# Performance work log

Measured on AMD Instinct MI355X. Metric: run time of the kernel, lower is better.

## Reference

```python
"""Two-layer conditioned hybrid decoder trunk.

Layer 0 (even): adaLN-modulated RMSNorm, then ONE combined input projection
whose columns are split between a short gated convolution mixer (A, 8 channel
groups of 64) and an HGRN2 gated linear recurrence with state expansion
(B, 4 heads, 128x128 state per head, chunkwise form). The two outputs are
concatenated and sent through ONE output projection, followed by a gated
residual add and an adaLN-modulated squared-ReLU MLP.
Layer 1 (odd): adaLN-modulated RMSNorm, gMLP-style chunked spatial gating
(C, 4 head groups, 128x128 causal position-mixing matrix per group), gated
residual add, squared-ReLU MLP. A final RMSNorm closes the trunk.

Inputs: x (BATCH, SEQ, D_MODEL) float32, c (BATCH, D_MODEL) float32, params.
Output: (BATCH, SEQ, D_MODEL).
"""
import jax, jax.numpy as jnp
from jax import lax
import numpy as np

D_MODEL = 1024
BATCH = 8
SEQ = 4096
DEPTH = 2

N_EVEN = (DEPTH + 1) // 2
N_ODD = DEPTH // 2
EPS = 1e-6
A_WIDTH = D_MODEL // 2
CONV_WIDTH = 3
B_WIDTH = D_MODEL // 2
HG_HEADS = 4
HG_DK = B_WIDTH // HG_HEADS
HG_DV = B_WIDTH // HG_HEADS
HG_CHUNK = 64
IN0_SIZES = (A_WIDTH, A_WIDTH, A_WIDTH, B_WIDTH, B_WIDTH, B_WIDTH, B_WIDTH)
IN0_COLS = sum(IN0_SIZES)
IN0_SPLITS = tuple(int(s) for s in np.cumsum(IN0_SIZES)[:-1])
GM_WIDTH = D_MODEL
GM_GROUPS = 4
GM_CHUNK = 128
D_FF = 4 * D_MODEL


def rmsnorm(x, g):
    xf = x.astype(jnp.float32)
    inv = lax.rsqrt(jnp.mean(xf * xf, axis=-1, keepdims=True) + EPS)
    return (xf * inv).astype(x.dtype) * g


def layernorm(x, g, b):
    xf = x.astype(jnp.float32)
    mu = jnp.mean(xf, axis=-1, keepdims=True)
    xc = xf - mu
    inv = lax.rsqrt(jnp.mean(xc * xc, axis=-1, keepdims=True) + EPS)
    return (xc * inv).astype(x.dtype) * g + b


def ada_modulation(c, w, b):
    m = jnp.einsum('bd,de->be', jax.nn.silu(c), w) + b
    return jnp.split(m[:, None, :], 6, axis=-1)


def short_conv_mixer(gate_b, gate_c, h, w_conv, b_conv):
    z = gate_c * h
    s = z.shape[1]
    zp = jnp.pad(z, ((0, 0), (CONV_WIDTH - 1, 0), (0, 0)))
    conv = b_conv
    for tap in range(CONV_WIDTH):
        conv = conv + zp[:, tap:tap + s, :] * w_conv[tap]
    return gate_b * conv


def hgrn2_mixer(q, f_logit, i, g, lower_bound, gain):
    f32 = jnp.float32
    bsz, s, _ = q.shape
    n_chunks = s // HG_CHUNK
    lb = lower_bound.astype(f32)
    f = lb + (1.0 - lb) * jax.nn.sigmoid(f_logit.astype(f32))
    log_f = jnp.log(f)
    k = 1.0 - f

    def to_chunks(t, d):
        return t.reshape(bsz, n_chunks, HG_CHUNK, HG_HEADS, d).transpose(1, 0, 3, 2, 4)

    qc = to_chunks(q.astype(f32), HG_DK)
    kc = to_chunks(k, HG_DK)
    lfc = to_chunks(log_f, HG_DK)
    vc = to_chunks(i.astype(f32), HG_DV)
    causal = jnp.tril(jnp.ones((HG_CHUNK, HG_CHUNK), dtype=bool))[:, :, None]

    def step(state, inp):
        qb, kb, lfb, vb = inp
        cum = jnp.cumsum(lfb, axis=2)
        o_inter = jnp.einsum('bhck,bhkv->bhcv', qb * jnp.exp(cum), state)
        diff = cum[:, :, :, None, :] - cum[:, :, None, :, :]
        decay = jnp.exp(jnp.where(causal, diff, -jnp.inf))
        scores = jnp.einsum('bhtk,bhtsk,bhsk->bhts', qb, decay, kb)
        o_intra = jnp.einsum('bhts,bhsv->bhtv', scores, vb)
        last = cum[:, :, -1:, :]
        k_dec = kb * jnp.exp(last - cum)
        new_state = (jnp.exp(last[:, :, 0, :])[..., None] * state
                     + jnp.einsum('bhck,bhcv->bhkv', k_dec, vb))
        return new_state, o_inter + o_intra

    s0 = jnp.zeros((bsz, HG_HEADS, HG_DK, HG_DV), f32)
    _, o = lax.scan(step, s0, (qc, kc, lfc, vc))
    o = o.transpose(1, 0, 3, 2, 4).reshape(bsz, s, HG_HEADS, HG_DV)
    o = o * lax.rsqrt(jnp.mean(o * o, axis=-1, keepdims=True) + EPS)
    o = o.reshape(bsz, s, HG_HEADS * HG_DV) * gain.astype(f32) * jax.nn.silu(g.astype(f32))
    return o.astype(q.dtype)


def spatial_gating_mixer(z, ln_g, ln_b, w_s, b_s):
    u, v = jnp.split(z, 2, axis=-1)
    v = layernorm(v, ln_g, ln_b)
    bsz, s, e = v.shape
    vc = v.reshape(bsz, s // GM_CHUNK, GM_CHUNK, GM_GROUPS, e // GM_GROUPS)
    mask = jnp.tril(jnp.ones((GM_CHUNK, GM_CHUNK), dtype=w_s.dtype))
    w = w_s * mask
    mixed = jnp.einsum('gts,bnsgd->bntgd', w, vc) + b_s.T[None, None, :, :, None]
    return u * mixed.reshape(bsz, s, e)


def setup_inputs(seed: int = 0) -> dict:
    key = jax.random.key(seed)
    ks = jax.random.split(key, 24)
    nrm = jax.random.normal
    D = D_MODEL
    inp = {}
    inp["x"] = nrm(ks[0], (BATCH, SEQ, D), jnp.float32)
    inp["c"] = nrm(ks[1], (BATCH, D), jnp.float32)
    inp["ada_w"] = nrm(ks[2], (DEPTH, D, 6 * D), jnp.float32) * D ** -0.5
    inp["ada_b"] = nrm(ks[3], (DEPTH, 6 * D), jnp.float32) * 0.02
    inp["norm_mix_g"] = 1.0 + 0.02 * nrm(ks[4], (DEPTH, D), jnp.float32)
    inp["norm_ffn_g"] = 1.0 + 0.02 * nrm(ks[5], (DEPTH, D), jnp.float32)
    inp["w_in0"] = nrm(ks[6], (N_EVEN, D, IN0_COLS), jnp.float32) * D ** -0.5
    inp["conv_w"] = nrm(ks[7], (N_EVEN, CONV_WIDTH, A_WIDTH), jnp.float32) * CONV_WIDTH ** -0.5
    inp["conv_b"] = 0.02 * nrm(ks[8], (N_EVEN, A_WIDTH), jnp.float32)
    inp["hg_lb"] = 0.5 * nrm(ks[9], (DEPTH + 1, B_WIDTH), jnp.float32)
    inp["hg_gain"] = 1.0 + 0.02 * nrm(ks[10], (N_EVEN, B_WIDTH), jnp.float32)
    inp["w_out0"] = nrm(ks[11], (N_EVEN, A_WIDTH + B_WIDTH, D), jnp.float32) * (A_WIDTH + B_WIDTH) ** -0.5
    inp["w_in1"] = nrm(ks[12], (N_ODD, D, 2 * GM_WIDTH), jnp.float32) * D ** -0.5
    inp["b_in1"] = 0.02 * nrm(ks[13], (N_ODD, 2 * GM_WIDTH), jnp.float32)
    inp["gm_ln_g"] = 1.0 + 0.02 * nrm(ks[14], (N_ODD, GM_WIDTH), jnp.float32)
    inp["gm_ln_b"] = 0.02 * nrm(ks[15], (N_ODD, GM_WIDTH), jnp.float32)
    inp["gm_ws"] = nrm(ks[16], (N_ODD, GM_GROUPS, GM_CHUNK, GM_CHUNK), jnp.float32) * GM_CHUNK ** -0.5
    inp["gm_bs"] = 1.0 + 0.02 * nrm(ks[17], (N_ODD, GM_GROUPS, GM_CHUNK), jnp.float32)
    inp["w_out1"] = nrm(ks[18], (N_ODD, GM_WIDTH, D), jnp.float32) * GM_WIDTH ** -0.5
    inp["w_ff1"] = nrm(ks[19], (DEPTH, D, D_FF), jnp.float32) * D ** -0.5
    inp["w_ff2"] = nrm(ks[20], (DEPTH, D_FF, D), jnp.float32) * D_FF ** -0.5
    inp["final_g"] = 1.0 + 0.02 * nrm(ks[21], (D,), jnp.float32)
    return inp


def reference(x, c, ada_w, ada_b, norm_mix_g, norm_ffn_g, w_in0, conv_w, conv_b,
              hg_lb, hg_gain, w_out0, w_in1, b_in1, gm_ln_g, gm_ln_b, gm_ws, gm_bs,
              w_out1, w_ff1, w_ff2, final_g):
    lower_bounds = jnp.cumsum(jax.nn.softmax(hg_lb.astype(jnp.float32), axis=0), axis=0)
    for layer in range(DEPTH):
        sh1, sc1, g1, sh2, sc2, g2 = ada_modulation(c, ada_w[layer], ada_b[layer])
        h = rmsnorm(x, norm_mix_g[layer]) * (1.0 + sc1) + sh1
        j = layer // 2
        if layer % 2 == 0:
            p = jnp.einsum('bsd,de->bse', h, w_in0[j])
            a_b, a_c, a_h, b_q, b_f, b_i, b_g = jnp.split(p, IN0_SPLITS, axis=-1)
            y_a = short_conv_mixer(a_b, a_c, a_h, conv_w[j], conv_b[j])
            y_b = hgrn2_mixer(b_q, b_f, b_i, b_g, lower_bounds[layer], hg_gain[j])
            y = jnp.einsum('bse,ed->bsd', jnp.concatenate([y_a, y_b], axis=-1), w_out0[j])
        else:
            z = jax.nn.gelu(jnp.einsum('bsd,de->bse', h, w_in1[j]) + b_in1[j])
            y = spatial_gating_mixer(z, gm_ln_g[j], gm_ln_b[j], gm_ws[j], gm_bs[j])
            y = jnp.einsum('bse,ed->bsd', y, w_out1[j])
        x = x + g1 * y
        h = rmsnorm(x, norm_ffn_g[layer]) * (1.0 + sc2) + sh2
        hid = jnp.square(jax.nn.relu(jnp.einsum('bsd,df->bsf', h, w_ff1[layer])))
        x = x + g2 * jnp.einsum('bsf,fd->bsd', hid, w_ff2[layer])
    return rmsnorm(x, final_g)
```

## Files before the change

### kernel.hip

```cpp
#include <hip/hip_runtime.h>
#include <hip/hip_cooperative_groups.h>
#include <cstdio>
#include <cstdint>
namespace cg = cooperative_groups;
namespace pg8 {
#define PG8_LAS __attribute__((address_space(3)))
typedef unsigned short bf16_t;
typedef short bf16x8 __attribute__((ext_vector_type(8)));
typedef float f32x4 __attribute__((ext_vector_type(4)));
typedef unsigned u32x4 __attribute__((ext_vector_type(4)));
constexpr int BM = 256, BK = 64, HALF = 128, HTB = HALF * BK * 2  , STAGE_BYTES = 8 * HTB, NXCD = 8, WGM = 8;

__host__ __device__ __forceinline__ int lds_byte(int r, int c) { const int st = (r >> 4) * 2 + (c >> 5), rr = r & 15, cc = c & 31, ob = rr * 64 + cc * 2; return st * 1024 + (ob ^ (((ob >> 9) & 1) << 5)); }
__host__ __device__ __forceinline__ void stage_rc(int b, int& R, int& C) { const int st = b / 1024, sb = b % 1024, swz = sb ^ (((sb >> 9) & 1) << 5); R = (st >> 1) * 16 + swz / 64; C = (st & 1) * 32 + (swz % 64) / 2; }
__host__ __device__ __forceinline__ int perm32(int rho) { const int n = rho >> 4, i = rho & 15; return 8 * (i >> 2) + 4 * n + (i & 3); }

struct Unit { int pm, pn; };
struct Gemm { const bf16_t* A; const bf16_t* Bt; int M, N, K; };

struct StaticOrder {
    int nM, nN, nwg, G, c;
    __host__ __device__ void init(int M, int N, int G_, int c_) { nM = M / BM; nN = N / BM; nwg = nM * nN; G = G_; c = c_; }
    __host__ __device__ bool next(int i, Unit& u) const {
        const long L = (long)i * G + c; if (L >= nwg) return false;
        int wgid = (int)L; { const int q = nwg / NXCD, r = nwg % NXCD, xcd = wgid % NXCD, off = wgid / NXCD; wgid = (xcd < r ? xcd * (q + 1) : r * (q + 1) + (xcd - r) * q) + off; }
        const int nig = WGM * nN, gid = wgid / nig, fm = gid * WGM, gsz = (nM - fm) < WGM ? (nM - fm) : WGM;
        u.pm = fm + ((wgid % nig) % gsz); u.pn = (wgid % nig) / gsz; return true;
    }
    __device__ __forceinline__ void a_ready(const Unit&) const {}
    __device__ __forceinline__ void done(const Unit&) const {}
};

__device__ __forceinline__ unsigned cvt_pk_bf16(float lo, float hi) { unsigned r; asm volatile("v_cvt_pk_bf16_f32 %0, %1, %2" : "=v"(r) : "v"(lo), "v"(hi)); return r; }
typedef float f32x2 __attribute__((ext_vector_type(2)));
__device__ __forceinline__ float gelu_tanh(float x) {
    const float u = 0.7978845608f * (x + 0.044715f * x * x * x);
    const float e = __builtin_amdgcn_exp2f(-2.0f * 1.4426950408889634f * u);
    return x * __builtin_amdgcn_rcpf(1.0f + e);
}
template <int ACT> struct EpiBf16 {
    static constexpr bool PERM = true, AFTER_DRAIN = false;
    bf16_t* O; int ldc; const float* bias;
    __device__ __forceinline__ void operator()(const f32x4 (&acc)[2][2][4][2], const Unit& u, int wr, int wc, int fr, int fq) const {
        const int row0 = u.pm * BM + wr * 64 + fr; const int col0 = u.pn * BM + wc * 32 + 8 * fq;
        f32x4 bv[2][2];
#pragma unroll
        for (int bj = 0; bj < 2; ++bj)
#pragma unroll
            for (int n = 0; n < 2; ++n) bv[bj][n] = bias ? *(const f32x4*)(bias + col0 + bj * HALF + 4 * n) : (f32x4){0.f, 0.f, 0.f, 0.f};
#pragma unroll
        for (int ai = 0; ai < 2; ++ai)
#pragma unroll
            for (int m = 0; m < 4; ++m) { bf16_t* rowp = O + (size_t)(row0 + ai * HALF + m * 16) * ldc + col0;
#pragma unroll
                for (int bj = 0; bj < 2; ++bj) { f32x4 v0 = acc[ai][bj][m][0] + bv[bj][0], v1 = acc[ai][bj][m][1] + bv[bj][1];
                    if (ACT == 1) {
#pragma unroll
                        for (int i = 0; i < 4; ++i) { v0[i] = gelu_tanh(v0[i]); v1[i] = gelu_tanh(v1[i]); } }
                    if (ACT == 2) {
#pragma unroll
                        for (int i = 0; i < 4; ++i) { const float a = fmaxf(v0[i], 0.f), b = fmaxf(v1[i], 0.f); v0[i] = a * a; v1[i] = b * b; } }
                    u32x4 w; w.x = cvt_pk_bf16(v0[0], v0[1]); w.y = cvt_pk_bf16(v0[2], v0[3]); w.z = cvt_pk_bf16(v1[0], v1[1]); w.w = cvt_pk_bf16(v1[2], v1[3]);
                    *(u32x4*)(rowp + bj * HALF) = w; } }
    }
};
struct EpiResGate {
    static constexpr bool PERM = false, AFTER_DRAIN = false;
    const float* base; float* out; const float* gate;
    __device__ __forceinline__ void operator()(const f32x4 (&acc)[2][2][4][2], const Unit& u, int wr, int wc, int fr, int fq) const {
        const int row0 = u.pm * BM + wr * 64 + fr; const int col0 = u.pn * BM + wc * 32 + 4 * fq; const int b = u.pm >> 4;
        f32x4 gv[2][2];
#pragma unroll
        for (int bj = 0; bj < 2; ++bj)
#pragma unroll
            for (int n = 0; n < 2; ++n) gv[bj][n] = *(const f32x4*)(gate + (size_t)b * 6144 + col0 + bj * HALF + n * 16);
#pragma unroll
        for (int ai = 0; ai < 2; ++ai) {
            f32x4 bs[4][2][2];
#pragma unroll
            for (int m = 0; m < 4; ++m) { const size_t off = (size_t)(row0 + ai * HALF + m * 16) * 1024 + col0;
#pragma unroll
                for (int bj = 0; bj < 2; ++bj)
#pragma unroll
                    for (int n = 0; n < 2; ++n) bs[m][bj][n] = *(const f32x4*)(base + off + bj * HALF + n * 16); }
#pragma unroll
            for (int m = 0; m < 4; ++m) { const size_t off = (size_t)(row0 + ai * HALF + m * 16) * 1024 + col0;
#pragma unroll
                for (int bj = 0; bj < 2; ++bj)
#pragma unroll
                    for (int n = 0; n < 2; ++n) *(f32x4*)(out + off + bj * HALF + n * 16) = bs[m][bj][n] + gv[bj][n] * acc[ai][bj][m][n]; }
            asm volatile("" ::: "memory"); }
    }
};
template <bool BASE_F32> struct EpiResGateBf {
    static constexpr bool PERM = true, AFTER_DRAIN = false;
    const void* base; bf16_t* out; const float* gate;
    __device__ __forceinline__ void operator()(const f32x4 (&acc)[2][2][4][2], const Unit& u, int wr, int wc, int fr, int fq) const {
        const int row0 = u.pm * BM + wr * 64 + fr; const int col0 = u.pn * BM + wc * 32 + 8 * fq; const int b = u.pm >> 4;
        f32x4 gv[2][2];
#pragma unroll
        for (int bj = 0; bj < 2; ++bj)
#pragma unroll
            for (int n = 0; n < 2; ++n) gv[bj][n] = *(const f32x4*)(gate + (size_t)b * 6144 + col0 + bj * HALF + 4 * n);
#pragma unroll
        for (int ai = 0; ai < 2; ++ai) {
            f32x4 bs[4][2][2];
#pragma unroll
            for (int m = 0; m < 4; ++m) { const size_t off = (size_t)(row0 + ai * HALF + m * 16) * 1024 + col0;
#pragma unroll
                for (int bj = 0; bj < 2; ++bj) {
                    if (BASE_F32) { bs[m][bj][0] = *(const f32x4*)((const float*)base + off + bj * HALF); bs[m][bj][1] = *(const f32x4*)((const float*)base + off + bj * HALF + 4); }
                    else { const u32x4 w = *(const u32x4*)((const bf16_t*)base + off + bj * HALF);
                        bs[m][bj][0] = (f32x4){__builtin_bit_cast(float, w.x << 16), __builtin_bit_cast(float, w.x & 0xffff0000u), __builtin_bit_cast(float, w.y << 16), __builtin_bit_cast(float, w.y & 0xffff0000u)};
                        bs[m][bj][1] = (f32x4){__builtin_bit_cast(float, w.z << 16), __builtin_bit_cast(float, w.z & 0xffff0000u), __builtin_bit_cast(float, w.w << 16), __builtin_bit_cast(float, w.w & 0xffff0000u)}; } } }
#pragma unroll
            for (int m = 0; m < 4; ++m) { const size_t off = (size_t)(row0 + ai * HALF + m * 16) * 1024 + col0;
// ... 76 lines not shown
            PG8_WAIT_V(8); PG8_WAIT_L(0); PG8_BAR; PG8_MMA(1, 0, At, B0); PG8_MMA(1, 1, At, B1); PG8_BAR; PG8_SCHED;
            } else {
            PG8_LDB(B0, 0, 0); PG8_SCHED; PG8_LDA(At, 0, 0); PG8_STAGE(PG8_SA(1, 1), a1 + hstep, voffA);
            PG8_WAIT_L(8); PG8_BAR; PG8_WAIT_L(0); PG8_MMA(0, 0, At, B0); PG8_BAR; PG8_SCHED;
            PG8_LDB(B1, 0, 1); PG8_STAGE(PG8_SB(0, 0), b2, voffB);
            PG8_BAR; PG8_WAIT_L(0); PG8_MMA(0, 1, At, B1); PG8_BAR;
            PG8_LDA(At, 0, 1); PG8_STAGE(PG8_SA(0, 0), a2, voffA);
            PG8_BAR; PG8_WAIT_L(0); PG8_MMA(1, 0, At, B0); PG8_BAR; PG8_SCHED;
            PG8_STAGE(PG8_SB(0, 1), b2 + hstep, voffB);
            PG8_WAIT_V(6); PG8_BAR; PG8_MMA(1, 1, At, B1); PG8_BAR;
            PG8_LDB(B0, 1, 0); PG8_SCHED; PG8_LDA(At, 1, 0); PG8_STAGE(PG8_SA(0, 1), a2 + hstep, voffA);
            PG8_WAIT_L(8); PG8_BAR; PG8_WAIT_L(0); PG8_MMA(0, 0, At, B0); PG8_BAR; PG8_SCHED;
            PG8_LDB(B1, 1, 1); PG8_STAGE(PG8_SB(1, 0), b3, voffB);
            PG8_BAR; PG8_WAIT_L(0); PG8_MMA(0, 1, At, B1); PG8_BAR;
            PG8_LDA(At, 1, 1); PG8_STAGE(PG8_SA(1, 0), a3, voffA);
            PG8_BAR; PG8_WAIT_L(0); PG8_MMA(1, 0, At, B0); PG8_BAR; PG8_SCHED;
            PG8_STAGE(PG8_SB(1, 1), b3 + hstep, voffB);
            PG8_WAIT_V(6); PG8_BAR; PG8_MMA(1, 1, At, B1); PG8_BAR;
            }
        }
        if constexpr (ALIGN_EPI) { if (wr == 0) PG8_BAR; }
        if constexpr (!Epi::AFTER_DRAIN) { E(acc, cur, wr, wc, fr, fq); S.done(cur); }
        if (!has_next) break;
#pragma unroll
        for (int a = 0; a < 2; ++a)
#pragma unroll
            for (int b = 0; b < 2; ++b)
#pragma unroll
                for (int m = 0; m < 4; ++m)
#pragma unroll
                    for (int n = 0; n < 2; ++n) acc[a][b][m][n] = (f32x4){0.f, 0.f, 0.f, 0.f};
        cur = nxt; cA = nA; cB = nB; ++ui;
        if constexpr (ALIGN_EPI) { if (wr == 1) PG8_BAR; }
    }
    PG8_WAIT_V(0);
    if constexpr (!ALIGN_EPI) { if (wr == 0) PG8_BAR; }
    PG8_BAR;
    if constexpr (Epi::AFTER_DRAIN) { E.fused(acc, cur, wr, wc, fr, fq, lds, wid, lane); S.done(cur); }
#undef PG8_SA
#undef PG8_SB
#undef PG8_STAGE
#undef PG8_LDA
#undef PG8_LDB
#undef PG8_MMA
#undef PG8_WAIT_V
#undef PG8_WAIT_L
#undef PG8_BAR
#undef PG8_SCHED
}
}
namespace mk {
#define LAS __attribute__((address_space(3)))
typedef unsigned short bf16;
typedef short bf16x8 __attribute__((ext_vector_type(8)));
typedef short s16x4 __attribute__((ext_vector_type(4)));
typedef float f32x4 __attribute__((ext_vector_type(4)));
typedef unsigned v4u __attribute__((ext_vector_type(4)));
typedef unsigned v2u __attribute__((ext_vector_type(2)));

constexpr int BATCH = 8, SEQ = 4096, D = 1024, M = BATCH * SEQ, FF = 4096, NIN0 = 3584, NIN1 = 2048;
constexpr int NT = 512;
constexpr float EPS = 1e-6f;
constexpr size_t MiB = 1u << 20;
constexpr size_t WS_MODP = 440 * MiB;
constexpr int NCH = 16;
constexpr size_t WS_MODF = 3 * MiB;
constexpr size_t WS_DEC = 4 * MiB;
constexpr size_t WS_BAR = 5 * MiB, BAR_ZERO_BYTES = 16384;
constexpr int MISC_OFF = 131072;
constexpr size_t WS_WIN0 = 8 * MiB, WS_WOUT0 = 15 * MiB, WS_WIN1 = 17 * MiB, WS_WOUT1 = 21 * MiB, WS_WFF1 = 23 * MiB, WS_WFF2 = 39 * MiB;
constexpr size_t WS_H = 56 * MiB;
constexpr size_t WS_P = 120 * MiB;
constexpr size_t WS_S = 376 * MiB;
constexpr size_t WS_XR = 376 * MiB;
constexpr size_t WS_END = 448 * MiB;
constexpr int LDS_BYTES = 147456;
constexpr int NPH = 18;

struct Args { const float* in[22]; float* out; unsigned char* ws; int ph_lo, ph_hi; };

__device__ __forceinline__ float bf2f(unsigned u) { return __builtin_bit_cast(float, u << 16); }
__device__ __forceinline__ float bflo(unsigned w) { return __builtin_bit_cast(float, w << 16); }
__device__ __forceinline__ float bfhi(unsigned w) { return __builtin_bit_cast(float, w & 0xffff0000u); }
__device__ __forceinline__ unsigned pk2(float lo, float hi) { return pg8::cvt_pk_bf16(lo, hi); }
__device__ __forceinline__ unsigned short f2bf(float f) { return (unsigned short)(pg8::cvt_pk_bf16(f, 0.f) & 0xffffu); }
__device__ __forceinline__ float wave_sum(float v) {
#pragma unroll
    for (int o = 1; o < 64; o <<= 1) v += __shfl_xor(v, o);
    return v;
}
__device__ __forceinline__ float sigmoidf_(float x) { return __builtin_amdgcn_rcpf(1.0f + __expf(-x)); }
__device__ __forceinline__ float siluf_(float x) { return x * sigmoidf_(x); }

__device__ __forceinline__ bf16x8 rowfrag(LAS const unsigned char* T, int pitchB, int r0, int k0, int fr, int fq) {
    return *(LAS const bf16x8*)(T + (r0 + fr) * pitchB + (k0 + 8 * fq) * 2);
}
typedef short v4i16_t __attribute__((ext_vector_type(4)));
__device__ __forceinline__ bf16x8 trfrag(LAS const unsigned char* T, int pitchB, int k0, int n0, int lane) {
    const int g = lane >> 4, q = (lane & 15) >> 2, pp = lane & 3;
    LAS const unsigned char* p0 = T + (k0 + 8 * g + q) * pitchB + (n0 + 4 * pp) * 2;
    const v4i16_t a = __builtin_amdgcn_ds_read_tr16_b64_v4i16((LAS v4i16_t*)p0);
    const v4i16_t b = __builtin_amdgcn_ds_read_tr16_b64_v4i16((LAS v4i16_t*)(p0 + 4 * pitchB));
    return (bf16x8){a.x, a.y, a.z, a.w, b.x, b.y, b.z, b.w};
}
#define MFMA16(a, b, c) __builtin_amdgcn_mfma_f32_16x16x32_bf16((a), (b), (c), 0, 0, 0)

#define XB_TMO      128
#define XB_XCNT(j)  (256  + 64 * (j))
#define XB_XSUB(j)  (1280 + 64 * (j))
#define XB_XGEN(j)  (2304 + 64 * (j))
#define XB_TOP      3328
#define XB_TOPGEN   3392
#define XCD_BAR_WORDS 3456
#define XB_SPIN_CAP (1u << 18)

__device__ __forceinline__ unsigned xb_ld(unsigned* p)              { return __hip_atomic_load(p, __ATOMIC_RELAXED, __HIP_MEMORY_SCOPE_AGENT); }
__device__ __forceinline__ unsigned xb_add(unsigned* p, unsigned v) { return __hip_atomic_fetch_add(p, v, __ATOMIC_RELAXED, __HIP_MEMORY_SCOPE_AGENT); }
__device__ __forceinline__ unsigned xb_xcc_id() { return (unsigned)__builtin_amdgcn_s_getreg((3 << 11) | 20) & 0xFu; }
#define XB_SPIN(cond, bar) do { unsigned _sp = 0; while (cond) { __builtin_amdgcn_s_sleep(1); \
    if ((++_sp & 255u) == 0u) { if (xb_ld(&(bar)[XB_TMO])) break; if (_sp > XB_SPIN_CAP) { atomicAdd(&(bar)[XB_TMO], 1u); break; } } } } while (0)

struct XcdBarrier {
    unsigned* bar; unsigned x;
    volatile LAS unsigned* st;
};

__device__ __forceinline__ XcdBarrier xcd_barrier_post(unsigned* bar, volatile LAS unsigned* st) {
    XcdBarrier b; b.bar = bar; b.x = xb_xcc_id(); b.st = st;
    if (threadIdx.x == 0) (void)xb_add(&bar[XB_XCNT(b.x)], 1u);
    return b;
}
__device__ __forceinline__ void xcd_barrier_complete(unsigned* bar, unsigned x, unsigned& nloc, unsigned& nx) {
    const unsigned G = gridDim.x * gridDim.y * gridDim.z;
    unsigned sum, cnt, mine, sp = 0u;
    for (;;) {
        sum = 0u; cnt = 0u; mine = 0u;
#pragma unroll
        for (unsigned j = 0; j < 16; ++j) { const unsigned c = xb_ld(&bar[XB_XCNT(j)]); sum += c; cnt += (c > 0u) ? 1u : 0u; mine = (j == x) ? c : mine; }
        if (sum == G) break;
        __builtin_amdgcn_s_sleep(1);
        if ((++sp & 255u) == 0u) { if (xb_ld(&bar[XB_TMO])) break; if (sp > XB_SPIN_CAP) { atomicAdd(&bar[XB_TMO], 1u); break; } }
    }
    nloc = mine > 0u ? mine : 1u; nx = cnt > 0u ? cnt : 1u;
}

__device__ __forceinline__ void xcd_barrier(const XcdBarrier& b) {
    asm volatile("s_waitcnt vmcnt(0)" ::: "memory");
    __syncthreads();
    if (threadIdx.x == 0) {
        unsigned* bar = b.bar;
        __builtin_amdgcn_s_waitcnt(0);
        unsigned nloc = b.st[0], nx = b.st[1];
        if (nloc == 0u) { xcd_barrier_complete(bar, b.x, nloc, nx); b.st[0] = nloc; b.st[1] = nx; }
        const unsigned old = xb_add(&bar[XB_XSUB(b.x)], 1u);
        const unsigned gen = old / nloc;
        if (old + 1u == (gen + 1u) * nloc) {
            __builtin_amdgcn_fence(__ATOMIC_RELEASE, "agent");
            asm volatile("s_waitcnt vmcnt(0)" ::: "memory");
            const unsigned og = xb_add(&bar[XB_TOP], 1u);
            const unsigned tg = og / nx;
            if (og + 1u == (tg + 1u) * nx) xb_add(&bar[XB_TOPGEN], 1u);
            else XB_SPIN(xb_ld(&bar[XB_TOPGEN]) == tg, bar);
            __builtin_amdgcn_fence(__ATOMIC_ACQUIRE, "agent");
            xb_add(&bar[XB_XGEN(b.x)], 1u);
            asm volatile("s_waitcnt vmcnt(0)" ::: "memory");
        } else {
            XB_SPIN(xb_ld(&bar[XB_XGEN(b.x)]) == gen, bar);
            __builtin_amdgcn_fence(__ATOMIC_ACQUIRE, "agent");
// ... 130 lines not shown
    }
}
__device__ __forceinline__ void phase_final_norm(const Args& a, int lane, int wave, int G) {
    const float* g = a.in[21]; const bf16* xr = (const bf16*)(a.ws + WS_XR);
    float gs[16];
#pragma unroll
    for (int j = 0; j < 2; ++j)
#pragma unroll
        for (int i = 0; i < 8; ++i) gs[8 * j + i] = g[lane * 8 + 512 * j + i];
    int m = blockIdx.x * 8 + wave;
    v4u n0 = (v4u){0u, 0u, 0u, 0u}, n1 = n0;
    if (m < M) { n0 = *(const v4u*)(xr + (size_t)m * 1024 + lane * 8); n1 = *(const v4u*)(xr + (size_t)m * 1024 + lane * 8 + 512); }
    for (; m < M; m += G * 8) {
        float x[16]; unpack8(n0, x, 0); unpack8(n1, x, 8);
        if (m + G * 8 < M) { n0 = *(const v4u*)(xr + (size_t)(m + G * 8) * 1024 + lane * 8); n1 = *(const v4u*)(xr + (size_t)(m + G * 8) * 1024 + lane * 8 + 512); }
        float ss = 0.f;
#pragma unroll
        for (int i = 0; i < 16; ++i) ss += x[i] * x[i];
        const float inv = 1.0f / sqrtf(wave_sum(ss) * (1.0f / 1024.0f) + EPS);
        float* o = a.out + (size_t)m * 1024 + lane * 8;
#pragma unroll
        for (int j = 0; j < 2; ++j) {
            *(f32x4*)(o + 512 * j) = (f32x4){x[8 * j] * inv * gs[8 * j], x[8 * j + 1] * inv * gs[8 * j + 1], x[8 * j + 2] * inv * gs[8 * j + 2], x[8 * j + 3] * inv * gs[8 * j + 3]};
            *(f32x4*)(o + 512 * j + 4) = (f32x4){x[8 * j + 4] * inv * gs[8 * j + 4], x[8 * j + 5] * inv * gs[8 * j + 5], x[8 * j + 6] * inv * gs[8 * j + 6], x[8 * j + 7] * inv * gs[8 * j + 7]};
        }
    }
}

__device__ __forceinline__ void conv_mixer(const Args& a, int tid, int G) {
    const bf16* p = (const bf16*)(a.ws + WS_P); bf16* y = (bf16*)(a.ws + WS_H);
    const float* cw = a.in[7]; const float* cb = a.in[8];
    for (int it = blockIdx.x * NT + tid; it < M * 64; it += G * NT) {
        const int m = it >> 6, c0 = (it & 63) * 8, t = m & (SEQ - 1);
        const bf16* pr = p + (size_t)m * NIN0 + c0;
        float conv[8];
#pragma unroll
        for (int i = 0; i < 8; ++i) conv[i] = cb[c0 + i];
#pragma unroll
        for (int tap = 0; tap < 3; ++tap) {
            const int dt = 2 - tap;
            if (t - dt >= 0) {
                const v4u cc = *(const v4u*)(pr - (size_t)dt * NIN0 + 512), hh = *(const v4u*)(pr - (size_t)dt * NIN0 + 1024);
#pragma unroll
                for (int i = 0; i < 4; ++i) {
                    conv[2 * i] += cw[tap * 512 + c0 + 2 * i] * (bflo(cc[i]) * bflo(hh[i]));
                    conv[2 * i + 1] += cw[tap * 512 + c0 + 2 * i + 1] * (bfhi(cc[i]) * bfhi(hh[i]));
                }
            }
        }
        const v4u bb = *(const v4u*)pr;
        v4u o;
#pragma unroll
        for (int i = 0; i < 4; ++i) o[i] = pk2(bflo(bb[i]) * conv[2 * i], bfhi(bb[i]) * conv[2 * i + 1]);
        *(v4u*)(y + (size_t)m * 1024 + c0) = o;
    }
}
constexpr int HP = 272;
constexpr int HG_SEG = 0, HG_QD = 2048, HG_QR = 19456, HG_KR = 36864, HG_V = 54272, HG_S = 71680, HG_P = 106496, HG_O = 19456;
constexpr int PP = 144;
constexpr int OP = 528;
__device__ __forceinline__ void hg_cum(const Args& a, LAS unsigned char* lds, int tid, int m0, int h, float (&cum)[16], float (&kk)[16], float& mid, float& last) {
    const int k = tid & 127, seg = tid >> 7, ch = h * 128 + k;
    const float* lbp = a.in[9];
    const float l0 = lbp[ch], l1 = lbp[512 + ch], l2 = lbp[1024 + ch], mx = fmaxf(l0, fmaxf(l1, l2));
    const float e0 = __expf(l0 - mx), e1 = __expf(l1 - mx), e2 = __expf(l2 - mx), lb = e0 / (e0 + e1 + e2);
    const bf16* p = (const bf16*)(a.ws + WS_P) + (size_t)(m0 + seg * 16) * NIN0 + 2048 + ch;
    float run = 0.f;
#pragma unroll
    for (int i = 0; i < 16; ++i) { const float x = bf2f(p[(size_t)i * NIN0]); const float f = lb + (1.0f - lb) * sigmoidf_(x); run += __logf(f); cum[i] = run; kk[i] = 1.0f - f; }
    LAS float* st = (LAS float*)(lds + HG_SEG);
    st[seg * 128 + k] = run;
    __syncthreads();
    const float s0 = st[k], s1 = st[128 + k], s2 = st[256 + k], s3 = st[384 + k];
    const float off = seg == 0 ? 0.f : (seg == 1 ? s0 : (seg == 2 ? s0 + s1 : s0 + s1 + s2));
    mid = s0 + s1; last = (s0 + s1) + (s2 + s3);
#pragma unroll
    for (int i = 0; i < 16; ++i) cum[i] += off;
}
__device__ __forceinline__ void load_tile128(LAS unsigned char* dst, const bf16* src, size_t src_pitch, int rows, int tid) {
    for (int id = tid; id < rows * 16; id += NT) { const int r = id >> 4, c = id & 15; *(LAS v4u*)(dst + r * HP + c * 16) = *(const v4u*)(src + (size_t)r * src_pitch + c * 8); }
}
__device__ __forceinline__ void hg_pass_a(const Args& a, LAS unsigned char* lds, int tid, int lane, int wave, int G) {
    const bf16* p = (const bf16*)(a.ws + WS_P);
    float* loc = a.out; float* dec = (float*)(a.ws + WS_DEC);
    for (int unit = blockIdx.x; unit < 2048; unit += G) {
        const int b = unit >> 8, h = (unit >> 6) & 3, c = unit & 63, m0 = b * SEQ + c * 64;
        float cum[16], kk[16], mid, last;
        hg_cum(a, lds, tid, m0, h, cum, kk, mid, last);
        const int k = tid & 127, seg = tid >> 7;
#pragma unroll
        for (int i = 0; i < 16; ++i) *(LAS unsigned short*)(lds + HG_KR + (seg * 16 + i) * HP + k * 2) = f2bf(kk[i] * __expf(last - cum[i]));
        if (seg == 0) dec[unit * 128 + k] = __expf(last);
        load_tile128(lds + HG_V, p + (size_t)m0 * NIN0 + 2560 + h * 128, NIN0, 64, tid);
        __syncthreads();
        f32x4 acc[8];
#pragma unroll
        for (int n = 0; n < 8; ++n) acc[n] = (f32x4){0.f, 0.f, 0.f, 0.f};
#pragma unroll
        for (int ks = 0; ks < 2; ++ks) {
            const bf16x8 A = trfrag(lds + HG_KR, HP, 32 * ks, 16 * wave, lane);
#pragma unroll
            for (int n = 0; n < 8; ++n) { const bf16x8 B = trfrag(lds + HG_V, HP, 32 * ks, 16 * n, lane); acc[n] = MFMA16(A, B, acc[n]); }
        }
        const int fr = lane & 15, fq = lane >> 4;
        float* lo = loc + (size_t)unit * 16384 + (16 * wave + 4 * fq) * 128 + fr;
#pragma unroll
        for (int n = 0; n < 8; ++n)
#pragma unroll
            for (int r = 0; r < 4; ++r) lo[r * 128 + 16 * n] = acc[n][r];
        __syncthreads();
    }
}
__device__ __forceinline__ void hg_pass_b(const Args& a, int tid, int G) {
    const float* loc = a.out; const float* dec = (const float*)(a.ws + WS_DEC); bf16* st = (bf16*)(a.ws + WS_S);
    for (int idx = blockIdx.x * NT + tid; idx < 32 * 128 * 32; idx += G * NT) {
        const int bh = idx >> 12, k = (idx >> 5) & 127, v4 = idx & 31;
        f32x4 S = (f32x4){0.f, 0.f, 0.f, 0.f};
        const size_t e0 = (size_t)bh * 64 * 16384 + k * 128 + v4 * 4;
#pragma unroll 8
        for (int c = 0; c < 64; ++c) {
            const f32x4 L = *(const f32x4*)(loc + e0 + (size_t)c * 16384); const float d = dec[(bh * 64 + c) * 128 + k];
            v2u w; w.x = pk2(S.x, S.y); w.y = pk2(S.z, S.w);
            *(v2u*)(st + e0 + (size_t)c * 16384) = w;
            S = S * d + L;
        }
    }
}
__device__ __forceinline__ void hg_pass_c(const Args& a, LAS unsigned char* lds, int tid, int lane, int wave, int G) {
    const bf16* p = (const bf16*)(a.ws + WS_P); const bf16* stg = (const bf16*)(a.ws + WS_S); bf16* y = (bf16*)(a.ws + WS_H);
    const float* gain = a.in[10];
    const int fr = lane & 15, fq = lane >> 4;
    for (int unit = blockIdx.x; unit < 2048; unit += G) {
        const int b = unit >> 8, h = (unit >> 6) & 3, c = unit & 63, m0 = b * SEQ + c * 64;
        {
            float cum[16], kk[16], mid, last;
            hg_cum(a, lds, tid, m0, h, cum, kk, mid, last);
            const int k = tid & 127, seg = tid >> 7;
            const bf16* qp = p + (size_t)(m0 + seg * 16) * NIN0 + 1536 + h * 128 + k;
#pragma unroll
            for (int i = 0; i < 16; ++i) {
                const float q = bf2f(qp[(size_t)i * NIN0]);
                const int o = (seg * 16 + i) * HP + k * 2;
                *(LAS unsigned short*)(lds + HG_QD + o) = f2bf(q * __expf(cum[i]));
                *(LAS unsigned short*)(lds + HG_QR + o) = f2bf(q * __expf(fminf(cum[i] - mid, 80.f)));
                *(LAS unsigned short*)(lds + HG_KR + o) = f2bf(kk[i] * __expf(fminf(mid - cum[i], 80.f)));
            }
        }
        load_tile128(lds + HG_V, p + (size_t)m0 * NIN0 + 2560 + h * 128, NIN0, 64, tid);
        load_tile128(lds + HG_S, stg + (size_t)unit * 16384, 128, 128, tid);
        __syncthreads();
        {
            const int tt = wave >> 1;
#pragma unroll
            for (int j = 0; j < 2; ++j) {
                const int stl = (wave & 1) * 2 + j;
                f32x4 sc = (f32x4){0.f, 0.f, 0.f, 0.f};
                if (stl <= tt) {
#pragma unroll
                    for (int ks = 0; ks < 4; ++ks) sc = MFMA16(rowfrag(lds + HG_QR, HP, 16 * tt, 32 * ks, fr, fq), rowfrag(lds + HG_KR, HP, 16 * stl, 32 * ks, fr, fq), sc);
                }
#pragma unroll
                for (int r = 0; r < 4; ++r) { const int t = 16 * tt + 4 * fq + r, s = 16 * stl + fr;
                    *(LAS unsigned short*)(lds + HG_P + t * PP + s * 2) = f2bf(s <= t ? sc[r] : 0.f); }
            }
        }
        __syncthreads();
        {
            const int tt = wave >> 1, n0 = (wave & 1) * 4;
            f32x4 acc[4];
#pragma unroll
            for (int n = 0; n < 4; ++n) acc[n] = (f32x4){0.f, 0.f, 0.f, 0.f};
#pragma unroll
            for (int ks = 0; ks < 4; ++ks) { const bf16x8 A = rowfrag(lds + HG_QD, HP, 16 * tt, 32 * ks, fr, fq);
#pragma unroll
                for (int n = 0; n < 4; ++n) acc[n] = MFMA16(A, trfrag(lds + HG_S, HP, 32 * ks, 16 * (n0 + n), lane), acc[n]); }
#pragma unroll
            for (int ks = 0; ks < 2; ++ks) { const bf16x8 A = rowfrag(lds + HG_P, PP, 16 * tt, 32 * ks, fr, fq);
#pragma unroll
                for (int n = 0; n < 4; ++n) acc[n] = MFMA16(A, trfrag(lds + HG_V, HP, 32 * ks, 16 * (n0 + n), lane), acc[n]); }
#pragma unroll
            for (int n = 0; n < 4; ++n)
#pragma unroll
                for (int r = 0; r < 4; ++r) *(LAS float*)(lds + HG_O + (16 * tt + 4 * fq + r) * OP + (16 * (n0 + n) + fr) * 4) = acc[n][r];
        }
        __syncthreads();
        {
            const int t = tid >> 3, part = tid & 7, v0 = part * 16;
            f32x4 o[4]; float ss = 0.f;
#pragma unroll
            for (int j = 0; j < 4; ++j) { o[j] = *(LAS const f32x4*)(lds + HG_O + t * OP + (v0 + 4 * j) * 4); ss += (o[j].x * o[j].x + o[j].y * o[j].y) + (o[j].z * o[j].z + o[j].w * o[j].w); }
            ss += __shfl_xor(ss, 1); ss += __shfl_xor(ss, 2); ss += __shfl_xor(ss, 4);
            const float inv = 1.0f / sqrtf(ss * (1.0f / 128.0f) + EPS);
            const bf16* gp = p + (size_t)(m0 + t) * NIN0 + 3072 + h * 128 + v0;
            const v4u g0 = *(const v4u*)gp, g1 = *(const v4u*)(gp + 8);
            const float* gn = gain + h * 128 + v0;
            v4u w0, w1;
#pragma unroll
            for (int i = 0; i < 4; ++i) {
                const float ga = bflo(g0[i]), gb = bfhi(g0[i]), gc = bflo(g1[i]), gd = bfhi(g1[i]);
                const int e = 2 * i;
                const float oa = o[e >> 2][e & 3], ob = o[(e + 1) >> 2][(e + 1) & 3], oc = o[(8 + e) >> 2][(8 + e) & 3], od = o[(9 + e) >> 2][(9 + e) & 3];
                w0[i] = pk2(oa * inv * gn[e] * siluf_(ga), ob * inv * gn[e + 1] * siluf_(gb));
                w1[i] = pk2(oc * inv * gn[8 + e] * siluf_(gc), od * inv * gn[9 + e] * siluf_(gd));
            }
// ... 35 lines not shown
                const float* wr = ws + (size_t)g * 16384 + t * 128 + s0;
#pragma unroll
                for (int j = 0; j < 4; ++j) {
                    const f32x4 w0 = *(const f32x4*)(wr + 8 * j), w1 = *(const f32x4*)(wr + 8 * j + 4);
                    const int s = s0 + 8 * j;
                    v4u o;
                    o.x = pk2(s + 0 <= t ? w0.x : 0.f, s + 1 <= t ? w0.y : 0.f); o.y = pk2(s + 2 <= t ? w0.z : 0.f, s + 3 <= t ? w0.w : 0.f);
                    o.z = pk2(s + 4 <= t ? w1.x : 0.f, s + 5 <= t ? w1.y : 0.f); o.w = pk2(s + 6 <= t ? w1.z : 0.f, s + 7 <= t ? w1.w : 0.f);
                    *(LAS v4u*)(lds + SG_W + t * HP + s * 2) = o;
                }
            }
#pragma unroll 2
            for (int i = 0; i < 8; ++i) {
                const int id = tid + NT * i, s = id >> 5, dc = (id & 31) * 8, col = g * 256 + dc;
                const v4u vv = *(const v4u*)(z + (size_t)(m0 + s) * NIN1 + 1024 + col);
                const float mean = stt[2 * s], rstd = stt[2 * s + 1];
                const f32x4 g0 = *(const f32x4*)(lng + col), g1 = *(const f32x4*)(lng + col + 4), b0 = *(const f32x4*)(lnb + col), b1 = *(const f32x4*)(lnb + col + 4);
                v4u o;
                o.x = pk2((bflo(vv.x) - mean) * rstd * g0.x + b0.x, (bfhi(vv.x) - mean) * rstd * g0.y + b0.y);
                o.y = pk2((bflo(vv.y) - mean) * rstd * g0.z + b0.z, (bfhi(vv.y) - mean) * rstd * g0.w + b0.w);
                o.z = pk2((bflo(vv.z) - mean) * rstd * g1.x + b1.x, (bfhi(vv.z) - mean) * rstd * g1.y + b1.y);
                o.w = pk2((bflo(vv.w) - mean) * rstd * g1.z + b1.z, (bfhi(vv.w) - mean) * rstd * g1.w + b1.w);
                *(LAS v4u*)(lds + SG_V + s * SGVP + dc * 2) = o;
            }
            __syncthreads();
            f32x4 acc[16];
#pragma unroll
            for (int n = 0; n < 16; ++n) acc[n] = (f32x4){0.f, 0.f, 0.f, 0.f};
            for (int ks = 0; ks < 4; ++ks) {
                if (32 * ks > 16 * wave + 15) break;
                const bf16x8 A = rowfrag(lds + SG_W, HP, 16 * wave, 32 * ks, fr, fq);
#pragma unroll
                for (int n = 0; n < 16; ++n) acc[n] = MFMA16(A, trfrag(lds + SG_V, SGVP, 32 * ks, 16 * n, lane), acc[n]);
            }
            __syncthreads();
#pragma unroll
            for (int r = 0; r < 4; ++r) {
                const int t = 16 * wave + 4 * fq + r; const float bsv = bs[g * 128 + t];
#pragma unroll
                for (int n = 0; n < 16; ++n) *(LAS unsigned short*)(lds + SG_V + t * SGVP + (16 * n + fr) * 2) = f2bf(acc[n][r] + bsv);
            }
            __syncthreads();
#pragma unroll 4
            for (int i = 0; i < 8; ++i) {
                const int id = tid + NT * i, t = id >> 5, dc = (id & 31) * 8;
                const v4u mx = *(LAS const v4u*)(lds + SG_V + t * SGVP + dc * 2);
                const v4u uu = *(const v4u*)(z + (size_t)(m0 + t) * NIN1 + g * 256 + dc);
                v4u o;
#pragma unroll
                for (int j = 0; j < 4; ++j) o[j] = pk2(bflo(mx[j]) * bflo(uu[j]), bfhi(mx[j]) * bfhi(uu[j]));
                *(v4u*)(y + (size_t)(m0 + t) * 1024 + g * 256 + dc) = o;
            }
            __syncthreads();
        }
    }
}

#ifndef MK_N_LAUNCHES
#define MK_N_LAUNCHES 1
#endif

__global__ void __launch_bounds__(512, 2) fwd(Args a) {
    extern __shared__ __attribute__((aligned(16))) unsigned char lds_raw[];
    LAS unsigned char* lds = (LAS unsigned char*)lds_raw;
    cg::grid_group grid = cg::this_grid();
    volatile LAS unsigned* MISC = (volatile LAS unsigned*)(lds + MISC_OFF);
    if (threadIdx.x < 16) MISC[threadIdx.x] = 0u;
    __syncthreads();
    const XcdBarrier xbar = xcd_barrier_post((unsigned*)(a.ws + WS_BAR), MISC + 8);
    const int lo = a.ph_lo, hi = a.ph_hi;
#define IN(k) (lo <= (k) && (k) < hi)
#ifndef DBL_MASK
#define DBL_MASK 0
#endif
#define REP(k) _Pragma("unroll 1") for (int rep_ = 0; rep_ <= ((DBL_MASK >> (k)) & 1); ++rep_)
#define SEAM(k) do { if (IN(k) && IN((k) + 1)) { xcd_barrier(xbar); } } while (0)
#define PHASE_VARS int tid = threadIdx.x; asm volatile("" : "+v"(tid)); int G = gridDim.x; asm volatile("" : "+s"(G)); \
    const int lane = tid & 63, wave = __builtin_amdgcn_readfirstlane(tid >> 6); (void)lane; (void)wave; \
    bf16* const H = (bf16*)(a.ws + WS_H); bf16* const P = (bf16*)(a.ws + WS_P); const float* const modf = (const float*)(a.ws + WS_MODF); (void)H; (void)P; (void)modf;
#define GEMM_RES(ph, l, ffn) if (IN(ph)) REP(ph) { PHASE_VARS \
        const bf16* Bt = (ffn) ? (const bf16*)(a.ws + WS_WFF2) + (size_t)(l) * 1024 * 4096 : (const bf16*)(a.ws + ((l) ? WS_WOUT1 : WS_WOUT0)); \
        pg8::Gemm g{(ffn) ? P : H, Bt, M, 1024, (ffn) ? 4096 : 1024}; pg8::StaticOrder S; S.init(M, 1024, G, (int)blockIdx.x); \
        if ((ph) == 6) { pg8::EpiResGateBf<true> E{a.in[0], (bf16*)(a.ws + WS_XR), modf + (size_t)(l) * 8 * 6144 + ((ffn) ? 5 : 2) * 1024}; \
            pg8::gemm_phase<pg8::EpiResGateBf<true>, pg8::StaticOrder, true, true>(lds, g, S, E); } \
        else { pg8::EpiResGateBf<false> E{a.ws + WS_XR, (bf16*)(a.ws + WS_XR), modf + (size_t)(l) * 8 * 6144 + ((ffn) ? 5 : 2) * 1024}; \
            pg8::gemm_phase<pg8::EpiResGateBf<false>, pg8::StaticOrder, true, true>(lds, g, S, E); } } SEAM(ph);
#define GEMM_FF1(ph, l) if (IN(ph)) REP(ph) { PHASE_VARS \
        pg8::Gemm g{H, (const bf16*)(a.ws + WS_WFF1) + (size_t)(l) * 4096 * 1024, M, FF, 1024}; pg8::StaticOrder S; S.init(M, FF, G, (int)blockIdx.x); \
        pg8::EpiBf16<2> E{P, FF, nullptr}; \
        pg8::gemm_phase<pg8::EpiBf16<2>, pg8::StaticOrder, true, true>(lds, g, S, E); } SEAM(ph);
#define NORM(ph, l, ffn) if (IN(ph)) REP(ph) { PHASE_VARS \
        phase_norm_bf(a, ((ffn) ? a.in[5] : a.in[4]) + (l) * 1024, (l), (ffn) ? 3 : 0, (ffn) ? 4 : 1, tid, lane, wave, G); } SEAM(ph);

    if (a.ph_hi > NPH) grid.sync();
    if (IN(0)) REP(0) { PHASE_VARS phase_prologue(a, lds, tid, lane, wave, G); } SEAM(0);
    if (IN(1)) REP(1) { PHASE_VARS phase_norm<true>(a, a.in[0], a.in[4], 0, 0, 1, tid, lane, wave, G); } SEAM(1);
    if (IN(2)) REP(2) { PHASE_VARS
        pg8::Gemm g{H, (const bf16*)(a.ws + WS_WIN0), M, NIN0, 1024}; pg8::StaticOrder S; S.init(M, NIN0, G, (int)blockIdx.x);
        pg8::EpiBf16<0> E{P, NIN0, nullptr};
        pg8::gemm_phase<pg8::EpiBf16<0>, pg8::StaticOrder, true, true>(lds, g, S, E); } SEAM(2);
    if (IN(3)) REP(3) { PHASE_VARS conv_mixer(a, tid, G); hg_pass_a(a, lds, tid, lane, wave, G); } SEAM(3);
    if (IN(4)) REP(4) { PHASE_VARS hg_pass_b(a, tid, G); } SEAM(4);
    if (IN(5)) REP(5) { PHASE_VARS hg_pass_c(a, lds, tid, lane, wave, G); } SEAM(5);
    GEMM_RES(6, 0, false)
    NORM(7, 0, true)
    GEMM_FF1(8, 0)
    GEMM_RES(9, 0, true)
    NORM(10, 1, false)
    if (IN(11)) REP(11) { PHASE_VARS
        pg8::Gemm g{H, (const bf16*)(a.ws + WS_WIN1), M, NIN1, 1024}; pg8::StaticOrder S; S.init(M, NIN1, G, (int)blockIdx.x);
        pg8::EpiBf16<1> E{P, NIN1, a.in[13]};
        pg8::gemm_phase<pg8::EpiBf16<1>, pg8::StaticOrder, true, true>(lds, g, S, E); } SEAM(11);
    if (IN(12)) REP(12) { PHASE_VARS phase_sgu(a, lds, tid, lane, wave, G); } SEAM(12);
    GEMM_RES(13, 1, false)
    NORM(14, 1, true)
    GEMM_FF1(15, 1)
    GEMM_RES(16, 1, true)
    if (IN(17)) REP(17) { PHASE_VARS phase_final_norm(a, lane, wave, G); }
}
}

extern "C" void kernel_launch(void* const* d_in, const int* in_sizes, int n_in, void* d_out, int out_size, void* d_ws, size_t ws_size, hipStream_t stream) {
    using namespace mk;
    static int grid = 0;
    if (grid == 0) {
        if (n_in != 22 || out_size != M * D || ws_size < WS_END) { fprintf(stderr, "kernel_launch: unexpected shapes (n_in %d out %d ws %zu)\n", n_in, out_size, ws_size); grid = -1; return; }
        int dev = 0, cus = 0, per_cu = 0;
        (void)hipGetDevice(&dev); (void)hipDeviceGetAttribute(&cus, hipDeviceAttributeMultiprocessorCount, dev);
        if (hipFuncSetAttribute((const void*)fwd, hipFuncAttributeMaxDynamicSharedMemorySize, LDS_BYTES) != hipSuccess) fprintf(stderr, "kernel_launch: hipFuncSetAttribute failed\n");
        if (hipOccupancyMaxActiveBlocksPerMultiprocessor(&per_cu, (const void*)fwd, NT, LDS_BYTES) != hipSuccess || per_cu < 1) { fprintf(stderr, "kernel_launch: occupancy query says %d\n", per_cu); per_cu = 1; }
        (void)hipGetLastError();
        grid = cus * per_cu;
        if (grid <= 0) grid = 256;
    }
    if (grid < 0) return;
    if (hipMemsetAsync((char*)d_ws + WS_BAR, 0, BAR_ZERO_BYTES, stream) != hipSuccess) fprintf(stderr, "kernel_launch: memset of barrier words failed\n");
    Args a{};
    for (int i = 0; i < 22; ++i) a.in[i] = (const float*)d_in[i];
    a.out = (float*)d_out; a.ws = (unsigned char*)d_ws;
#if MK_N_LAUNCHES == 1
    a.ph_lo = 0; a.ph_hi = NPH;
    void* args[] = {&a};
    hipError_t e = hipLaunchCooperativeKernel((const void*)fwd, dim3(grid), dim3(NT), args, LDS_BYTES, stream);
    if (e != hipSuccess) fprintf(stderr, "cooperative launch failed: %s (grid %d)\n", hipGetErrorString(e), grid);
#else
    for (int ph = 0; ph < NPH; ++ph) {
        a.ph_lo = ph; a.ph_hi = ph + 1;
        hipLaunchKernelGGL(fwd, dim3(grid), dim3(NT), LDS_BYTES, stream, a);
    }
#endif
}
```

Baseline: 1.988 ms.

## Store HGRN2 chunk states in bf16, use compiler bf16 conversion, tweak residual GEMM flag

The per-chunk local state outer products in HGRN2 pass A are now written as bf16 (packed pairs, with MFMA operands swapped so each lane writes contiguous columns) instead of fp32. Pass B reads them back as bf16, which halves that intermediate's traffic. The bf16 pack helpers drop inline asm in favour of __builtin_convertvector so the compiler can schedule them. The residual GEMMs also flip a gemm_phase template flag from true to false. Storing the states in bf16 costs precision, and the flag flip changes the GEMM pipeline in a way the visible code does not explain.

```diff
diff --git a/kernel.hip b/kernel.hip
--- a/kernel.hip
+++ b/kernel.hip
@@ -31,7 +31,9 @@
     __device__ __forceinline__ void done(const Unit&) const {}
 };
 
-__device__ __forceinline__ unsigned cvt_pk_bf16(float lo, float hi) { unsigned r; asm volatile("v_cvt_pk_bf16_f32 %0, %1, %2" : "=v"(r) : "v"(lo), "v"(hi)); return r; }
+typedef float f32x2c_t __attribute__((ext_vector_type(2)));
+typedef __bf16 bf16x2c_t __attribute__((ext_vector_type(2)));
+__device__ __forceinline__ unsigned cvt_pk_bf16(float lo, float hi) { const f32x2c_t v = {lo, hi}; const bf16x2c_t b = __builtin_convertvector(v, bf16x2c_t); return __builtin_bit_cast(unsigned, b); }
 typedef float f32x2 __attribute__((ext_vector_type(2)));
 __device__ __forceinline__ float gelu_tanh(float x) {
     const float u = 0.7978845608f * (x + 0.044715f * x * x * x);
@@ -274,8 +276,10 @@
 __device__ __forceinline__ float bf2f(unsigned u) { return __builtin_bit_cast(float, u << 16); }
 __device__ __forceinline__ float bflo(unsigned w) { return __builtin_bit_cast(float, w << 16); }
 __device__ __forceinline__ float bfhi(unsigned w) { return __builtin_bit_cast(float, w & 0xffff0000u); }
-__device__ __forceinline__ unsigned pk2(float lo, float hi) { return pg8::cvt_pk_bf16(lo, hi); }
-__device__ __forceinline__ unsigned short f2bf(float f) { return (unsigned short)(pg8::cvt_pk_bf16(f, 0.f) & 0xffffu); }
+typedef float f32x2_t __attribute__((ext_vector_type(2)));
+typedef __bf16 bf16x2_t __attribute__((ext_vector_type(2)));
+__device__ __forceinline__ unsigned pk2(float lo, float hi) { const f32x2_t v = {lo, hi}; const bf16x2_t b = __builtin_convertvector(v, bf16x2_t); return __builtin_bit_cast(unsigned, b); }
+__device__ __forceinline__ unsigned short f2bf(float f) { return __builtin_bit_cast(unsigned short, (__bf16)f); }
 __device__ __forceinline__ float wave_sum(float v) {
 #pragma unroll
     for (int o = 1; o < 64; o <<= 1) v += __shfl_xor(v, o);
@@ -572,7 +576,7 @@
 }
 __device__ __forceinline__ void hg_pass_a(const Args& a, LAS unsigned char* lds, int tid, int lane, int wave, int G) {
     const bf16* p = (const bf16*)(a.ws + WS_P);
-    float* loc = a.out; float* dec = (float*)(a.ws + WS_DEC);
+    bf16* loc = (bf16*)a.out; float* dec = (float*)(a.ws + WS_DEC);
     for (int unit = blockIdx.x; unit < 2048; unit += G) {
         const int b = unit >> 8, h = (unit >> 6) & 3, c = unit & 63, m0 = b * SEQ + c * 64;
         float cum[16], kk[16], mid, last;
@@ -588,28 +592,27 @@
         for (int n = 0; n < 8; ++n) acc[n] = (f32x4){0.f, 0.f, 0.f, 0.f};
 #pragma unroll
         for (int ks = 0; ks < 2; ++ks) {
-            const bf16x8 A = trfrag(lds + HG_KR, HP, 32 * ks, 16 * wave, lane);
-#pragma unroll
-            for (int n = 0; n < 8; ++n) { const bf16x8 B = trfrag(lds + HG_V, HP, 32 * ks, 16 * n, lane); acc[n] = MFMA16(A, B, acc[n]); }
+            const bf16x8 B = trfrag(lds + HG_KR, HP, 32 * ks, 16 * wave, lane);
+#pragma unroll
+            for (int n = 0; n < 8; ++n) { const bf16x8 A = trfrag(lds + HG_V, HP, 32 * ks, 16 * n, lane); acc[n] = MFMA16(A, B, acc[n]); }
         }
         const int fr = lane & 15, fq = lane >> 4;
-        float* lo = loc + (size_t)unit * 16384 + (16 * wave + 4 * fq) * 128 + fr;
-#pragma unroll
-        for (int n = 0; n < 8; ++n)
-#pragma unroll
-            for (int r = 0; r < 4; ++r) lo[r * 128 + 16 * n] = acc[n][r];
+        bf16* lo = loc + (size_t)unit * 16384 + (16 * wave + fr) * 128 + 4 * fq;
+#pragma unroll
+        for (int n = 0; n < 8; ++n) { v2u w; w.x = pk2(acc[n][0], acc[n][1]); w.y = pk2(acc[n][2], acc[n][3]); *(v2u*)(lo + 16 * n) = w; }
         __syncthreads();
     }
 }
 __device__ __forceinline__ void hg_pass_b(const Args& a, int tid, int G) {
-    const float* loc = a.out; const float* dec = (const float*)(a.ws + WS_DEC); bf16* st = (bf16*)(a.ws + WS_S);
+    const bf16* loc = (const bf16*)a.out; const float* dec = (const float*)(a.ws + WS_DEC); bf16* st = (bf16*)(a.ws + WS_S);
     for (int idx = blockIdx.x * NT + tid; idx < 32 * 128 * 32; idx += G * NT) {
         const int bh = idx >> 12, k = (idx >> 5) & 127, v4 = idx & 31;
         f32x4 S = (f32x4){0.f, 0.f, 0.f, 0.f};
         const size_t e0 = (size_t)bh * 64 * 16384 + k * 128 + v4 * 4;
 #pragma unroll 8
         for (int c = 0; c < 64; ++c) {
-            const f32x4 L = *(const f32x4*)(loc + e0 + (size_t)c * 16384); const float d = dec[(bh * 64 + c) * 128 + k];
+            const v2u Lw = *(const v2u*)(loc + e0 + (size_t)c * 16384); const float d = dec[(bh * 64 + c) * 128 + k];
+            const f32x4 L = (f32x4){bflo(Lw.x), bfhi(Lw.x), bflo(Lw.y), bfhi(Lw.y)};
             v2u w; w.x = pk2(S.x, S.y); w.y = pk2(S.z, S.w);
             *(v2u*)(st + e0 + (size_t)c * 16384) = w;
             S = S * d + L;
@@ -811,9 +814,9 @@
         const bf16* Bt = (ffn) ? (const bf16*)(a.ws + WS_WFF2) + (size_t)(l) * 1024 * 4096 : (const bf16*)(a.ws + ((l) ? WS_WOUT1 : WS_WOUT0)); \
         pg8::Gemm g{(ffn) ? P : H, Bt, M, 1024, (ffn) ? 4096 : 1024}; pg8::StaticOrder S; S.init(M, 1024, G, (int)blockIdx.x); \
         if ((ph) == 6) { pg8::EpiResGateBf<true> E{a.in[0], (bf16*)(a.ws + WS_XR), modf + (size_t)(l) * 8 * 6144 + ((ffn) ? 5 : 2) * 1024}; \
-            pg8::gemm_phase<pg8::EpiResGateBf<true>, pg8::StaticOrder, true, true>(lds, g, S, E); } \
+            pg8::gemm_phase<pg8::EpiResGateBf<true>, pg8::StaticOrder, false, true>(lds, g, S, E); } \
         else { pg8::EpiResGateBf<false> E{a.ws + WS_XR, (bf16*)(a.ws + WS_XR), modf + (size_t)(l) * 8 * 6144 + ((ffn) ? 5 : 2) * 1024}; \
-            pg8::gemm_phase<pg8::EpiResGateBf<false>, pg8::StaticOrder, true, true>(lds, g, S, E); } } SEAM(ph);
+            pg8::gemm_phase<pg8::EpiResGateBf<false>, pg8::StaticOrder, false, true>(lds, g, S, E); } } SEAM(ph);
 #define GEMM_FF1(ph, l) if (IN(ph)) REP(ph) { PHASE_VARS \
         pg8::Gemm g{H, (const bf16*)(a.ws + WS_WFF1) + (size_t)(l) * 4096 * 1024, M, FF, 1024}; pg8::StaticOrder S; S.init(M, FF, G, (int)blockIdx.x); \
         pg8::EpiBf16<2> E{P, FF, nullptr}; \
```

After: 1.934 ms. 2.7% less time.
